# Kernel tuning notes

Measured on AMD Instinct MI355X. Metric: run time of the kernel, lower is better.

The kernel has to match this reference:

```python
import jax, jax.numpy as jnp
from jax import lax

D_MODEL = 1024
BATCH = 8
SEQ = 2048
DEPTH = 2
DEC_BATCH = 128
DEC_SEQ = 1

MIX_W = D_MODEL
RWKV_W = MIX_W // 2
CONV_W = MIX_W - RWKV_W
HEAD_SIZE = 64
N_RWKV_HEADS = RWKV_W // HEAD_SIZE
DECAY_LORA = 64
AAA_LORA = 64
MV_LORA = 32
GATE_LORA = 128
CONV_K = 3
N_MEM = 256
N_XHEADS = 4
XHEAD_DIM = D_MODEL // N_XHEADS
FFN_W = ((8 * D_MODEL // 3 + 127) // 128) * 128
FFN_K = 3
EPS = 1e-6
GN_EPS = HEAD_SIZE * 1e-5
RWKV_COLS = 3 * RWKV_W + DECAY_LORA + AAA_LORA + GATE_LORA
IN_COLS = RWKV_COLS + 3 * CONV_W
RWKV_SPLITS = (RWKV_W, 2 * RWKV_W, 3 * RWKV_W, 3 * RWKV_W + DECAY_LORA, 3 * RWKV_W + DECAY_LORA + AAA_LORA)


def rmsnorm(x, g):
    xf = x.astype(jnp.float32)
    y = xf * lax.rsqrt(jnp.mean(xf * xf, axis=-1, keepdims=True) + EPS)
    return (y * g.astype(jnp.float32)).astype(x.dtype)


def causal_dwconv(u, prev, w):
    K = w.shape[0]
    T = u.shape[1]
    ext = jnp.concatenate([prev.astype(u.dtype), u], axis=1)
    out = w[0] * ext[:, 0:T]
    for j in range(1, K):
        out = out + w[j] * ext[:, j:j + T]
    return out, ext[:, -(K - 1):]


def wkv_scan(S0, r, decay, k, v, a, b):
    def step(S, inp):
        r_t, d_t, k_t, v_t, a_t, b_t = inp
        Sa = jnp.einsum('bhvk,bhk->bhv', S, a_t)
        S = S * d_t[:, :, None, :] + Sa[..., :, None] * b_t[..., None, :] + v_t[..., :, None] * k_t[..., None, :]
        return S, jnp.einsum('bhvk,bhk->bhv', S, r_t)
    xs = tuple(jnp.swapaxes(t, 0, 1) for t in (r, decay, k, v, a, b))
    S, ys = lax.scan(step, S0, xs)
    return S, jnp.swapaxes(ys, 0, 1)


def rwkv7_group(p_cur, p_prev, S0, v_first, l, P):
    B, T, _ = p_cur.shape
    f32 = jnp.float32
    p_shift = jnp.concatenate([p_prev.astype(p_cur.dtype), p_cur[:, :-1]], axis=1)
    z = p_cur + (p_shift - p_cur) * P['mu_shift'][l]
    r, k, v, wl, al, gl = jnp.split(z, RWKV_SPLITS, axis=-1)
    w = -jax.nn.softplus(-(P['w0'][l] + jnp.tanh(wl) @ P['w2'][l]).astype(f32)) - 0.5
    decay = jnp.exp(-jnp.exp(w))
    a = jax.nn.sigmoid((P['a0'][l] + al @ P['a2'][l]).astype(f32))
    g = jax.nn.sigmoid(gl) @ P['g2'][l]
    if v_first is None:
        v_first = v
    else:
        vmix = jax.nn.sigmoid(P['v0'][l - 1] + (v @ P['v1'][l - 1]) @ P['v2'][l - 1])
        v = v + (v_first - v) * vmix
    hs = lambda t: t.reshape(B, T, N_RWKV_HEADS, HEAD_SIZE).astype(f32)
    ph = lambda t: t.reshape(N_RWKV_HEADS, HEAD_SIZE).astype(f32)
    r_h, k_h, v_h, a_h, d_h = hs(r), hs(k), hs(v), hs(a), hs(decay)
    kk = k_h * ph(P['k_k'][l])
    kk = kk / jnp.maximum(jnp.sqrt(jnp.sum(kk * kk, axis=-1, keepdims=True)), 1e-12)
    k_h = k_h * (1.0 + (a_h - 1.0) * ph(P['k_a'][l]))
    S, y = wkv_scan(S0.astype(f32), r_h, d_h, k_h, v_h, -kk, kk * a_h)
    mean = jnp.mean(y, axis=-1, keepdims=True)
    var = jnp.mean(jnp.square(y - mean), axis=-1, keepdims=True)
    y = (y - mean) * lax.rsqrt(var + GN_EPS) * ph(P['ln_x_w'][l]) + ph(P['ln_x_b'][l])
    y = y + jnp.sum(r_h * k_h * ph(P['r_k'][l]), axis=-1, keepdims=True) * v_h
    out = y.reshape(B, T, RWKV_W).astype(p_cur.dtype) * g
    return out, S, v_first


def layer(x, l, mem_k, mem_v, shift_prev, wkv_prev, conv_prev, ffn_prev, v_first, P):
    B, T, _ = x.shape
    xn = rmsnorm(x, P['norm_mix'][l])
    w_in = P['w_in'][l]
    proj = xn @ w_in
    p_rwkv, p_conv = proj[..., :RWKV_COLS], proj[..., RWKV_COLS:]
    p_prev = (shift_prev.astype(xn.dtype) @ w_in[:, :RWKV_COLS])[:, None, :]
    y_a, wkv_new, v_first = rwkv7_group(p_rwkv, p_prev, wkv_prev, v_first, l, P)
    gate_b, gate_c, h_in = jnp.split(p_conv, 3, axis=-1)
    conv_out, conv_new = causal_dwconv(gate_c * h_in, conv_prev, P['conv_w'][l])
    y_b = gate_b * conv_out
    x = x + jnp.concatenate([y_a, y_b], axis=-1) @ P['w_out'][l]
    xq = rmsnorm(x, P['norm_x'][l])
    q = (xq @ P['wq'][l]).reshape(B, T, N_XHEADS, XHEAD_DIM)
    s = jnp.einsum('bthd,bmhd->bhtm', q, mem_k.astype(q.dtype)).astype(jnp.float32) * (XHEAD_DIM ** -0.5)
    p = jax.nn.softmax(s, axis=-1).astype(x.dtype)
    o = jnp.einsum('bhtm,bmhd->bthd', p, mem_v.astype(x.dtype)).reshape(B, T, D_MODEL)
    x = x + o @ P['wo'][l]
    xf = rmsnorm(x, P['norm_ffn'][l])
    up = xf @ P['w_up'][l]
    upc, ffn_new = causal_dwconv(up, ffn_prev, P['ffn_conv_w'][l])
    u, gt = jnp.split(upc, 2, axis=-1)
    x = x + (jax.nn.silu(gt) * u) @ P['w_down'][l]
    return x, xn[:, -1], wkv_new, conv_new, ffn_new, v_first


def trunk(x, mem_k, mem_v, shift0, wkv0, conv0, ffn0, P):
    v_first = None
    shs, wks, cvs, ffs = [], [], [], []
    for l in range(DEPTH):
        x, sh, S, cs, fs, v_first = layer(x, l, mem_k[l], mem_v[l], shift0[l], wkv0[l], conv0[l], ffn0[l], v_first, P)
        shs.append(sh)
        wks.append(S)
        cvs.append(cs)
        ffs.append(fs)
    y = rmsnorm(x, P['norm_final'])
    return y, jnp.stack(shs), jnp.stack(wks), jnp.stack(cvs), jnp.stack(ffs)


def setup_inputs(seed: int = 0) -> dict:
    key = jax.random.key(seed)
    ks = iter(jax.random.split(key, 48))
    nrm = lambda shape, scale: jax.random.normal(next(ks), shape, jnp.float32) * scale
    L = DEPTH
    D = D_MODEL
    H, N = N_RWKV_HEADS, HEAD_SIZE
    d = {}
    d['x_prompt'] = nrm((BATCH, SEQ, D), 1.0)
    d['x_sample'] = nrm((DEC_BATCH, DEC_SEQ, D), 1.0)
    d['mem_prompt'] = nrm((BATCH, N_MEM, D), 1.0)
    d['state_shift'] = nrm((L, DEC_BATCH, D), 1.0)
    d['state_wkv'] = nrm((L, DEC_BATCH, H, N, N), 0.3)
    d['state_conv'] = nrm((L, DEC_BATCH, CONV_K - 1, CONV_W), 1.0)
    d['state_ffn'] = nrm((L, DEC_BATCH, FFN_K - 1, 2 * FFN_W), 1.0)
    d['cache_mem_k'] = nrm((L, DEC_BATCH, N_MEM, N_XHEADS, XHEAD_DIM), 1.0)
    d['cache_mem_v'] = nrm((L, DEC_BATCH, N_MEM, N_XHEADS, XHEAD_DIM), 1.0)
    d['norm_mix'] = 1.0 + nrm((L, D), 0.02)
    d['w_in'] = nrm((L, D, IN_COLS), D ** -0.5)
    d['mu_shift'] = jax.random.uniform(next(ks), (L, RWKV_COLS), jnp.float32)
    d['w0'] = jax.random.uniform(next(ks), (L, RWKV_W), jnp.float32, -2.0, 1.0)
    d['w2'] = nrm((L, DECAY_LORA, RWKV_W), 0.1)
    d['a0'] = nrm((L, RWKV_W), 0.1)
    d['a2'] = nrm((L, AAA_LORA, RWKV_W), 0.1)
    d['g2'] = nrm((L, GATE_LORA, RWKV_W), GATE_LORA ** -0.5)
    d['v0'] = nrm((L - 1, RWKV_W), 0.1)
    d['v1'] = nrm((L - 1, RWKV_W, MV_LORA), RWKV_W ** -0.5)
    d['v2'] = nrm((L - 1, MV_LORA, RWKV_W), 0.1)
    d['k_k'] = 0.85 + nrm((L, RWKV_W), 0.02)
    d['k_a'] = 1.0 + nrm((L, RWKV_W), 0.02)
    d['r_k'] = nrm((L, RWKV_W), 0.1)
    d['ln_x_w'] = 1.0 + nrm((L, RWKV_W), 0.02)
    d['ln_x_b'] = nrm((L, RWKV_W), 0.02)
    d['conv_w'] = nrm((L, CONV_K, CONV_W), CONV_K ** -0.5)
    d['w_out'] = nrm((L, MIX_W, D), MIX_W ** -0.5)
    d['norm_x'] = 1.0 + nrm((L, D), 0.02)
    d['norm_mem'] = 1.0 + nrm((L, D), 0.02)
    d['wq'] = nrm((L, D, D), D ** -0.5)
    d['wk'] = nrm((L, D, D), D ** -0.5)
    d['wv'] = nrm((L, D, D), D ** -0.5)
    d['wo'] = nrm((L, D, D), D ** -0.5)
    d['norm_ffn'] = 1.0 + nrm((L, D), 0.02)
    d['w_up'] = nrm((L, D, 2 * FFN_W), D ** -0.5)
    d['ffn_conv_w'] = nrm((L, FFN_K, 2 * FFN_W), FFN_K ** -0.5)
    d['w_down'] = nrm((L, FFN_W, D), FFN_W ** -0.5)
    d['norm_final'] = 1.0 + nrm((D,), 0.02)
    return d


def reference(x_prompt, x_sample, mem_prompt, state_shift, state_wkv, state_conv, state_ffn,
              cache_mem_k, cache_mem_v, norm_mix, w_in, mu_shift, w0, w2, a0, a2, g2, v0, v1, v2,
              k_k, k_a, r_k, ln_x_w, ln_x_b, conv_w, w_out, norm_x, norm_mem, wq, wk, wv, wo,
              norm_ffn, w_up, ffn_conv_w, w_down, norm_final):
    P = dict(norm_mix=norm_mix, w_in=w_in, mu_shift=mu_shift, w0=w0, w2=w2, a0=a0, a2=a2, g2=g2,
             v0=v0, v1=v1, v2=v2, k_k=k_k, k_a=k_a, r_k=r_k, ln_x_w=ln_x_w, ln_x_b=ln_x_b,
             conv_w=conv_w, w_out=w_out, norm_x=norm_x, wq=wq, wo=wo, norm_ffn=norm_ffn,
             w_up=w_up, ffn_conv_w=ffn_conv_w, w_down=w_down, norm_final=norm_final)
    Bp, Mp = mem_prompt.shape[0], mem_prompt.shape[1]
    mks, mvs = [], []
    for l in range(DEPTH):
        mn = rmsnorm(mem_prompt, norm_mem[l])
        mks.append((mn @ wk[l]).reshape(Bp, Mp, N_XHEADS, XHEAD_DIM))
        mvs.append((mn @ wv[l]).reshape(Bp, Mp, N_XHEADS, XHEAD_DIM))
    mem_k_p = jnp.stack(mks)
    mem_v_p = jnp.stack(mvs)
    dt = x_prompt.dtype
    shift0 = jnp.zeros((DEPTH, Bp, D_MODEL), dt)
    wkv0 = jnp.zeros((DEPTH, Bp, N_RWKV_HEADS, HEAD_SIZE, HEAD_SIZE), jnp.float32)
    conv0 = jnp.zeros((DEPTH, Bp, CONV_K - 1, CONV_W), dt)
    ffn0 = jnp.zeros((DEPTH, Bp, FFN_K - 1, 2 * FFN_W), dt)
    y_prompt, shift_p, wkv_p, conv_p, ffn_p = trunk(x_prompt, mem_k_p, mem_v_p, shift0, wkv0, conv0, ffn0, P)
    y_sample, shift_s, wkv_s, conv_s, ffn_s = trunk(x_sample, cache_mem_k, cache_mem_v, state_shift, state_wkv, state_conv, state_ffn, P)
    return (y_prompt, y_sample, shift_p, wkv_p, conv_p, ffn_p, mem_k_p, mem_v_p, shift_s, wkv_s, conv_s, ffn_s)
```

## Files before the change

### kernel.hip

```cpp
#include <hip/hip_runtime.h>
#include <hip/hip_cooperative_groups.h>
#include <cstdio>
#include <cstdint>
namespace cg = cooperative_groups;

#ifndef PH_MASK
#define PH_MASK 0xFFFFF
#endif
#define PHON(k) (((PH_MASK) >> (k)) & 1)
#ifndef REP_MASK
#define REP_MASK 0
#endif
#ifndef MK_PER_PHASE
#define MK_PER_PHASE 0
#endif

#define LAS __attribute__((address_space(3)))
typedef unsigned short bf16_t;
typedef short bf16x8 __attribute__((ext_vector_type(8)));
typedef float f32x4 __attribute__((ext_vector_type(4)));
typedef unsigned u32x4 __attribute__((ext_vector_type(4)));
typedef unsigned u32x2 __attribute__((ext_vector_type(2)));
#define LDS_WAIT() asm volatile("s_waitcnt lgkmcnt(0)" ::: "memory")

// ... 418 lines not shown
    for (int j = 0; j < 8; ++j) pf[j] = 0.f;
    if (prv) { const u32x4 p = *(const u32x4*)(prv + col); unpack8(p, pf); }
    const f32x4 m0 = *(const f32x4*)(mu + col), m1 = *(const f32x4*)(mu + col + 4);
#pragma unroll
    for (int j = 0; j < 4; ++j) { z[j] = cf[j] + (pf[j] - cf[j]) * m0[j]; z[4 + j] = cf[4 + j] + (pf[4 + j] - cf[4 + j]) * m1[j]; }
}

__device__ __forceinline__ float fsig(float x) { return __builtin_amdgcn_rcpf(1.f + __expf(-x)); }
__device__ __forceinline__ void mixw(u32x2 c, u32x2 p, const LAS float* mu, float* z) {
    const f32x4 m4 = *(const LAS f32x4*)mu;
    const float cf[4] = {bflo(c.x), bfhi(c.x), bflo(c.y), bfhi(c.y)}, pf[4] = {bflo(p.x), bfhi(p.x), bflo(p.y), bfhi(p.y)};
#pragma unroll
    for (int j = 0; j < 4; ++j) z[j] = cf[j] + (pf[j] - cf[j]) * m4[j];
}
__device__ __forceinline__ void prep_phase(LAS unsigned char* lds, const Args& a, int l, int tid, int lane, int wave, int gw) {
    unsigned char* ws = a.ws;
    const bf16_t* PROJ = (const bf16_t*)(ws + OFF_PROJ);
    const float* mu = a.in[I_MU] + l * 1792;
    if (gw < NB + NS) {
        const int row = gw < NB ? gw * 2048 + 2047 : MP + (gw - NB);
        float* dst = gw < NB ? a.out + O_SHP + (size_t)(l * NB + gw) * D : a.out + O_SHS + (size_t)(l * NS + (gw - NB)) * D;
        const float* X = (const float*)(ws + OFF_X) + (size_t)row * D;
        const float rs = rsqrtf(((const float*)(ws + OFF_SS))[3 * l * MROWS + row] * (1.f / 1024.f) + EPS);
#pragma unroll
        for (int j = 0; j < 4; ++j) { const f32x4 v = *(const f32x4*)(X + 4 * lane + 256 * j), gn = *(const f32x4*)(a.in[I_NMIX] + l * D + 4 * lane + 256 * j);
            *(f32x4*)(dst + 4 * lane + 256 * j) = v * rs * gn; }
    }
    LAS bf16_t* WL2 = (LAS bf16_t*)lds;
    LAS bf16_t* WLA = (LAS bf16_t*)(lds + 18432);
    LAS bf16_t* WLG = (LAS bf16_t*)(lds + 36864);
    LAS bf16_t* WLV = (LAS bf16_t*)(lds + 71680);
    LAS float* PAR = (LAS float*)(lds + 81920);
    LAS bf16_t* LA = (LAS bf16_t*)(lds + 88064);
    LAS bf16_t* LW = (LAS bf16_t*)(lds + 121856);
    const int hp = blockIdx.x & 3;
    {
        const bf16_t* W2T = (const bf16_t*)(ws + OFF_W2) + (size_t)l * 512 * 64 + (size_t)hp * 128 * 64;
        const bf16_t* A2T = (const bf16_t*)(ws + OFF_A2) + (size_t)l * 512 * 64 + (size_t)hp * 128 * 64;
        const bf16_t* G2T = (const bf16_t*)(ws + OFF_G2) + (size_t)l * 512 * 128 + (size_t)hp * 128 * 128;
        const bf16_t* V2T = (const bf16_t*)(ws + OFF_V2) + (size_t)hp * 128 * 32;
#pragma unroll
        for (int q = 0; q < 2; ++q) { const int i = tid + 512 * q, n = i >> 3, c = (i & 7) * 8;
            *(LAS u32x4*)(WL2 + n * 72 + c) = *(const u32x4*)(W2T + n * 64 + c); *(LAS u32x4*)(WLA + n * 72 + c) = *(const u32x4*)(A2T + n * 64 + c); }
#pragma unroll
        for (int q = 0; q < 4; ++q) { const int i = tid + 512 * q, n = i >> 4, c = (i & 15) * 8; *(LAS u32x4*)(WLG + n * 136 + c) = *(const u32x4*)(G2T + n * 128 + c); }
        { const int n = tid >> 2, c = (tid & 3) * 8; *(LAS u32x4*)(WLV + n * 40 + c) = *(const u32x4*)(V2T + n * 32 + c); }
        if (tid < 128) {
            const int ch = hp * 128 + tid;
            PAR[tid] = a.in[I_W0][l * 512 + ch]; PAR[128 + tid] = a.in[I_A0][l * 512 + ch]; PAR[256 + tid] = a.in[I_KK][l * 512 + ch]; PAR[384 + tid] = a.in[I_KA][l * 512 + ch];
            PAR[512 + tid] = a.in[I_RK][l * 512 + ch]; PAR[640 + tid] = l == 1 ? a.in[I_V0][ch] : 0.f; PAR[768 + tid] = mu[ch]; PAR[896 + tid] = mu[512 + ch]; PAR[1024 + tid] = mu[1024 + ch];
        }
    }
    float* SA = (float*)(ws + OFF_SA); float* SB = (float*)(ws + OFF_SB); float* SD = (float*)(ws + OFF_SD); float* SK = (float*)(ws + OFF_SK);
    float* SRD = (float*)(ws + OFF_SRD); float* GG = (float*)(ws + OFF_G); float* SV = (float*)(ws + (l == 0 ? OFF_SV0 : OFF_SV1));
    const float* SV0 = (const float*)(ws + OFF_SV0);
    float* SBR = (float*)(ws + OFF_SBR); float* SKR = (float*)(ws + OFF_SKR); float* RKR = (float*)(ws + OFF_RKR);
    const int mt = wave & 3, hh = wave >> 2, h = hp * 2 + hh, fr = lane & 15, fq = lane >> 4;
    constexpr int NTILE = MTOK / 64;
    for (int tile = blockIdx.x >> 2; tile < NTILE; tile += gridDim.x >> 2) {
        const int m0 = tile * 64;
        {
            u32x4 cu[4], pv[4];
#pragma unroll
            for (int q = 0; q < 4; ++q) {
                const int row = (tid >> 5) + 16 * q, ch = tid & 31, m = m0 + row;
                const bf16_t* prv = prev_row(PROJ, m);
                cu[q] = *(const u32x4*)(PROJ + (size_t)m * LDP + 1536 + ch * 8);
                pv[q] = prv ? *(const u32x4*)(prv + 1536 + ch * 8) : (u32x4){0u, 0u, 0u, 0u};
            }
            u32x2 vc = (u32x2){0u, 0u}, vp = vc;
            if (l == 1) {
                const int m = m0 + (tid >> 3), j4 = (tid & 7) * 4; const bf16_t* prv = prev_row(PROJ, m);
                vc = *(const u32x2*)(PROJ + (size_t)m * LDP + INC + j4); if (prv) vp = *(const u32x2*)(prv + INC + 32 + j4);
            }
            const int ch = tid & 31;
            const f32x4 m0v = *(const f32x4*)(mu + 1536 + ch * 8), m1v = *(const f32x4*)(mu + 1536 + ch * 8 + 4);
#pragma unroll
            for (int q = 0; q < 4; ++q) {
                const int row = (tid >> 5) + 16 * q;
                float cf[8], pf[8], z[8]; unpack8(cu[q], cf); unpack8(pv[q], pf);
#pragma unroll
                for (int j = 0; j < 4; ++j) { z[j] = cf[j] + (pf[j] - cf[j]) * m0v[j]; z[4 + j] = cf[4 + j] + (pf[4 + j] - cf[4 + j]) * m1v[j]; }
                if (ch < 8) {
#pragma unroll
                    for (int j = 0; j < 8; ++j) z[j] = 2.f * fsig(2.f * z[j]) - 1.f;
                } else if (ch >= 16) {
#pragma unroll
                    for (int j = 0; j < 8; ++j) z[j] = fsig(z[j]);
                }
                u32x4 w; w.x = pk2(z[0], z[1]); w.y = pk2(z[2], z[3]); w.z = pk2(z[4], z[5]); w.w = pk2(z[6], z[7]);
                *(LAS u32x4*)(LA + row * 264 + ch * 8) = w;
            }
            if (l == 1) {
                u32x2 w; w.x = pk2(bflo(vc.x) + bflo(vp.x), bfhi(vc.x) + bfhi(vp.x)); w.y = pk2(bflo(vc.y) + bflo(vp.y), bfhi(vc.y) + bfhi(vp.y));
                *(LAS u32x2*)(LW + (tid >> 3) * 40 + (tid & 7) * 4) = w;
            }
        }
        __syncthreads();
        const int m = m0 + mt * 16 + fr;
        const bf16_t* cur = PROJ + (size_t)m * LDP; const bf16_t* prv = prev_row(PROJ, m);
        u32x2 cR[4], cK[4], cV[4], pR[4], pK[4], pV[4]; f32x4 vf[4];
#pragma unroll
        for (int nt = 0; nt < 4; ++nt) {
            const int ch = h * 64 + nt * 16 + fq * 4;
            cR[nt] = *(const u32x2*)(cur + ch); cK[nt] = *(const u32x2*)(cur + 512 + ch); cV[nt] = *(const u32x2*)(cur + 1024 + ch);
            pR[nt] = (u32x2){0u, 0u}; pK[nt] = pR[nt]; pV[nt] = pR[nt];
            if (prv) { pR[nt] = *(const u32x2*)(prv + ch); pK[nt] = *(const u32x2*)(prv + 512 + ch); pV[nt] = *(const u32x2*)(prv + 1024 + ch); }
            vf[nt] = (f32x4){0.f, 0.f, 0.f, 0.f};
            if (l == 1) vf[nt] = *(const f32x4*)(SV0 + (size_t)m * 512 + ch);
        }
        float ssq = 0.f;
#pragma unroll
        for (int nt = 0; nt < 4; ++nt) {
            const int cl = hh * 64 + nt * 16 + fq * 4; float kz[4]; mixw(cK[nt], pK[nt], PAR + 896 + cl, kz);
            const f32x4 kk4 = *(const LAS f32x4*)(PAR + 256 + cl);
#pragma unroll
            for (int j = 0; j < 4; ++j) { const float kk = kz[j] * kk4[j]; ssq += kk * kk; }
        }
        ssq += __shfl_xor(ssq, 16); ssq += __shfl_xor(ssq, 32);
        const float inv = 1.f / fmaxf(sqrtf(ssq), 1e-12f);
        float br = 0.f, kr = 0.f, rkr = 0.f;
#pragma unroll
        for (int nt = 0; nt < 4; ++nt) {
            const int cl = hh * 64 + nt * 16 + fq * 4, ch = h * 64 + nt * 16 + fq * 4, nl = hh * 64 + nt * 16 + fr;
            f32x4 dl = (f32x4){0.f, 0.f, 0.f, 0.f}, al = dl, gl = dl, vm = dl;
            bf16x8 af[8];
#pragma unroll
            for (int ks = 0; ks < 8; ++ks) af[ks] = *(const LAS bf16x8*)(LA + (mt * 16 + fr) * 264 + ks * 32 + fq * 8);
            const bf16x8 avv = *(const LAS bf16x8*)(LW + (mt * 16 + fr) * 40 + fq * 8);
#pragma unroll
            for (int ks = 0; ks < 2; ++ks) {
                dl = __builtin_amdgcn_mfma_f32_16x16x32_bf16(*(const LAS bf16x8*)(WL2 + nl * 72 + ks * 32 + fq * 8), af[ks], dl, 0, 0, 0);
                al = __builtin_amdgcn_mfma_f32_16x16x32_bf16(*(const LAS bf16x8*)(WLA + nl * 72 + ks * 32 + fq * 8), af[2 + ks], al, 0, 0, 0);
            }
#pragma unroll
            for (int ks = 0; ks < 4; ++ks) gl = __builtin_amdgcn_mfma_f32_16x16x32_bf16(*(const LAS bf16x8*)(WLG + nl * 136 + ks * 32 + fq * 8), af[4 + ks], gl, 0, 0, 0);
            if (l == 1) vm = __builtin_amdgcn_mfma_f32_16x16x32_bf16(*(const LAS bf16x8*)(WLV + nl * 40 + fq * 8), avv, vm, 0, 0, 0);
            float rz[4], kz[4], vz[4];
            mixw(cR[nt], pR[nt], PAR + 768 + cl, rz); mixw(cK[nt], pK[nt], PAR + 896 + cl, kz); mixw(cV[nt], pV[nt], PAR + 1024 + cl, vz);
            const f32x4 w0 = *(const LAS f32x4*)(PAR + cl), a0 = *(const LAS f32x4*)(PAR + 128 + cl), kk4 = *(const LAS f32x4*)(PAR + 256 + cl);
            const f32x4 ka4 = *(const LAS f32x4*)(PAR + 384 + cl), rk4 = *(const LAS f32x4*)(PAR + 512 + cl), v04 = *(const LAS f32x4*)(PAR + 640 + cl);
            f32x4 oa, ob, od, ok, ord_, ov;
#pragma unroll
            for (int j = 0; j < 4; ++j) {
                const float dcy = __expf(-0.60653065971f * fsig(w0[j] + dl[j]));
                const float av_ = fsig(a0[j] + al[j]);
                float vj = vz[j];
                if (l == 1) { const float vmix = fsig(v04[j] + vm[j]); vj = vj + (vf[nt][j] - vj) * vmix; }
                const float kk = kz[j] * kk4[j] * inv, k2 = kz[j] * (1.f + (av_ - 1.f) * ka4[j]);
                oa[j] = -kk; ob[j] = kk * av_; od[j] = dcy; ok[j] = k2; ord_[j] = rz[j] * dcy; ov[j] = vj;
                br += ob[j] * rz[j]; kr += k2 * rz[j]; rkr += rz[j] * k2 * rk4[j];
            }
            const size_t o = (size_t)m * 512 + ch;
            *(f32x4*)(SA + o) = oa; *(f32x4*)(SB + o) = ob; *(f32x4*)(SD + o) = od; *(f32x4*)(SK + o) = ok; *(f32x4*)(SRD + o) = ord_; *(f32x4*)(SV + o) = ov; *(f32x4*)(GG + o) = gl;
            __builtin_amdgcn_sched_barrier(0);
        }
        br += __shfl_xor(br, 16); br += __shfl_xor(br, 32); kr += __shfl_xor(kr, 16); kr += __shfl_xor(kr, 32); rkr += __shfl_xor(rkr, 16); rkr += __shfl_xor(rkr, 32);
        if (fq == 0) { SBR[m * 8 + h] = br; SKR[m * 8 + h] = kr; RKR[m * 8 + h] = rkr; }
        __syncthreads();
    }
}

__device__ __forceinline__ void convB_token(const Args& a, int l, int m, int lane) {
    unsigned char* ws = a.ws;
    const bf16_t* __restrict__ PROJ = (const bf16_t*)(ws + OFF_PROJ);
    bf16_t* __restrict__ YAB = (bf16_t*)(ws + OFF_YAB);
    const int cb = lane * 8;
        const bf16_t* pr = PROJ + (size_t)m * LDP;
        float gb[8], gc[8], hi[8], u0[8], u1[8], u2[8];
        unpack8(*(const u32x4*)(pr + 1792 + cb), gb); unpack8(*(const u32x4*)(pr + 2304 + cb), gc); unpack8(*(const u32x4*)(pr + 2816 + cb), hi);
#pragma unroll
        for (int j = 0; j < 8; ++j) { u0[j] = gc[j] * hi[j]; u1[j] = 0.f; u2[j] = 0.f; }
        if (m < MP) {
            const int t = m & 2047;
            if (t >= 1) { unpack8(*(const u32x4*)(pr - LDP + 2304 + cb), gc); unpack8(*(const u32x4*)(pr - LDP + 2816 + cb), hi);
#pragma unroll
                for (int j = 0; j < 8; ++j) u1[j] = gc[j] * hi[j]; }
            if (t >= 2) { unpack8(*(const u32x4*)(pr - 2 * LDP + 2304 + cb), gc); unpack8(*(const u32x4*)(pr - 2 * LDP + 2816 + cb), hi);
#pragma unroll
                for (int j = 0; j < 8; ++j) u2[j] = gc[j] * hi[j]; }
            if (t >= 2046) { float* dst = a.out + O_CONVP + (size_t)((l * NB + (m >> 11)) * 2 + (t - 2046)) * 512 + cb;
                *(f32x4*)dst = (f32x4){u0[0], u0[1], u0[2], u0[3]}; *(f32x4*)(dst + 4) = (f32x4){u0[4], u0[5], u0[6], u0[7]}; }
        } else {
            const int i = m - MP; const float* sc = a.in[I_SCONV] + (size_t)(l * NS + i) * 2 * 512 + cb;
            const f32x4 a0 = *(const f32x4*)sc, a1 = *(const f32x4*)(sc + 4), b0 = *(const f32x4*)(sc + 512), b1 = *(const f32x4*)(sc + 516);
#pragma unroll
            for (int j = 0; j < 4; ++j) { u2[j] = a0[j]; u2[4 + j] = a1[j]; u1[j] = b0[j]; u1[4 + j] = b1[j]; }
            float* dst = a.out + O_CONVS + (size_t)(l * NS + i) * 2 * 512 + cb;
            *(f32x4*)dst = b0; *(f32x4*)(dst + 4) = b1;
            *(f32x4*)(dst + 512) = (f32x4){u0[0], u0[1], u0[2], u0[3]}; *(f32x4*)(dst + 516) = (f32x4){u0[4], u0[5], u0[6], u0[7]};
        }
        const float* cw = a.in[I_CONVW] + (size_t)l * 3 * 512 + cb;
        float ob[8];
#pragma unroll
        for (int j = 0; j < 8; ++j) ob[j] = gb[j] * (cw[j] * u2[j] + cw[512 + j] * u1[j] + cw[1024 + j] * u0[j]);
        u32x4 w2; w2.x = pk2(ob[0], ob[1]); w2.y = pk2(ob[2], ob[3]); w2.z = pk2(ob[4], ob[5]); w2.w = pk2(ob[6], ob[7]);
        *(u32x4*)(YAB + (size_t)m * 1024 + 512 + cb) = w2;
}

typedef float f32x2 __attribute__((ext_vector_type(2)));
__device__ __forceinline__ float scan_step(float (&s)[4], const f32x4 av, const f32x4 bv, const f32x4 dv, const f32x4 kv, const f32x4 rd, float vi, float br, float kr) {
    f32x2 s01 = (f32x2){s[0], s[1]}, s23 = (f32x2){s[2], s[3]};
    f32x2 t = s01 * (f32x2){av[0], av[1]}; t = __builtin_elementwise_fma(s23, (f32x2){av[2], av[3]}, t);
    f32x2 u = s01 * (f32x2){rd[0], rd[1]}; u = __builtin_elementwise_fma(s23, (f32x2){rd[2], rd[3]}, u);
    float pa = t.x + t.y, py = u.x + u.y;
    pa = red16(pa); py = red16(py);
    const f32x2 pav = (f32x2){pa, pa}, viv = (f32x2){vi, vi};
    f32x2 w01 = (f32x2){kv[0], kv[1]} * viv; w01 = __builtin_elementwise_fma((f32x2){bv[0], bv[1]}, pav, w01);
    f32x2 w23 = (f32x2){kv[2], kv[3]} * viv; w23 = __builtin_elementwise_fma((f32x2){bv[2], bv[3]}, pav, w23);
    s01 = __builtin_elementwise_fma(s01, (f32x2){dv[0], dv[1]}, w01);
    s23 = __builtin_elementwise_fma(s23, (f32x2){dv[2], dv[3]}, w23);
    s[0] = s01.x; s[1] = s01.y; s[2] = s23.x; s[3] = s23.y;
    return py + pa * br + vi * kr;
}

__device__ __forceinline__ void scan_phase(LAS unsigned char* lds, const Args& a, int l, int tid, int lane, int wave) {
    unsigned char* ws = a.ws;
    const float* SA = (const float*)(ws + OFF_SA); const float* SB = (const float*)(ws + OFF_SB); const float* SD = (const float*)(ws + OFF_SD); const float* SK = (const float*)(ws + OFF_SK);
    const float* SRD = (const float*)(ws + OFF_SRD); const float* SV = (const float*)(ws + (l == 0 ? OFF_SV0 : OFF_SV1));
    const float* SBR = (const float*)(ws + OFF_SBR); const float* SKR = (const float*)(ws + OFF_SKR);
    float* Y = (float*)(ws + OFF_Y);
    constexpr int TC = 32, CB = 5 * TC * 64 + TC * 16 + 2 * TC;
    LAS float* L = (LAS float*)lds;
    const int j4 = lane >> 4, c = lane & 15;
    for (int ci = blockIdx.x; ci < 256; ci += gridDim.x) {
        const int hc = ci >> 2, rg = ci & 3, b = hc >> 3, h = hc & 7;
        const int st = tid >> 4, c16 = tid & 15;
        const int rl = (wave & 3) * 4 + j4;
        float s[4] = {0.f, 0.f, 0.f, 0.f};
        f32x4 pa, pb, pd, pk, pr; float pv, ps = 0.f;
        {
            const size_t m = (size_t)b * 2048 + st; const size_t o = m * 512 + h * 64 + c16 * 4;
            pa = *(const f32x4*)(SA + o); pb = *(const f32x4*)(SB + o); pd = *(const f32x4*)(SD + o); pk = *(const f32x4*)(SK + o); pr = *(const f32x4*)(SRD + o);
            pv = SV[m * 512 + h * 64 + rg * 16 + c16];
            if (tid < 32) ps = SBR[((size_t)b * 2048 + tid) * 8 + h]; else if (tid < 64) ps = SKR[((size_t)b * 2048 + tid - 32) * 8 + h];
        }
        {
            LAS float* B0 = L;
            *(LAS f32x4*)(B0 + st * 64 + c16 * 4) = pa; *(LAS f32x4*)(B0 + 2048 + st * 64 + c16 * 4) = pb; *(LAS f32x4*)(B0 + 4096 + st * 64 + c16 * 4) = pd;
            *(LAS f32x4*)(B0 + 6144 + st * 64 + c16 * 4) = pk; *(LAS f32x4*)(B0 + 8192 + st * 64 + c16 * 4) = pr; B0[10240 + st * 16 + c16] = pv;
            if (tid < 64) B0[10752 + tid] = ps;
        }
        __syncthreads();
        for (int n = 0; n < TT / TC; ++n) {
            LAS float* Bc = L + (n & 1) * CB; LAS float* Bn = L + ((n + 1) & 1) * CB; LAS float* yb = L + 2 * CB + (n & 1) * 512;
            const bool more = n + 1 < TT / TC;
            if (more) {
                const size_t m = (size_t)b * 2048 + (n + 1) * TC + st; const size_t o = m * 512 + h * 64 + c16 * 4;
                pa = *(const f32x4*)(SA + o); pb = *(const f32x4*)(SB + o); pd = *(const f32x4*)(SD + o); pk = *(const f32x4*)(SK + o); pr = *(const f32x4*)(SRD + o);
                pv = SV[m * 512 + h * 64 + rg * 16 + c16];
                if (tid < 32) ps = SBR[((size_t)b * 2048 + (n + 1) * TC + tid) * 8 + h]; else if (tid < 64) ps = SKR[((size_t)b * 2048 + (n + 1) * TC + tid - 32) * 8 + h];
            }
            if (wave < 4) {
                LAS float* ybase = (c == 0) ? (yb + rl) : (L + 2 * CB + 1024 + lane);
                const LAS float* p0 = Bc + c * 4;
                f32x4 av = *(const LAS f32x4*)p0, bv = *(const LAS f32x4*)(p0 + 2048), dv = *(const LAS f32x4*)(p0 + 4096), kv = *(const LAS f32x4*)(p0 + 6144), rd = *(const LAS f32x4*)(p0 + 8192);
                float vi = Bc[10240 + rl], br = Bc[10752], kr = Bc[10784];
#pragma unroll 8
                for (int t = 0; t < TC; ++t) {
                    const int tn = (t + 1 < TC) ? t + 1 : t;
                    const LAS float* p = Bc + tn * 64 + c * 4;
                    const f32x4 av2 = *(const LAS f32x4*)p, bv2 = *(const LAS f32x4*)(p + 2048), dv2 = *(const LAS f32x4*)(p + 4096), kv2 = *(const LAS f32x4*)(p + 6144), rd2 = *(const LAS f32x4*)(p + 8192);
                    const float vi2 = Bc[10240 + tn * 16 + rl], br2 = Bc[10752 + tn], kr2 = Bc[10784 + tn];
                    const float y = scan_step(s, av, bv, dv, kv, rd, vi, br, kr);
                    ybase[t * 16] = y;
                    av = av2; bv = bv2; dv = dv2; kv = kv2; rd = rd2; vi = vi2; br = br2; kr = kr2;
                }
            }
            else {
                const int hw4 = wave - 4;
                if (l == 0 && n < 14) {
                    const int d = (blockIdx.x * 4 + hw4) + 1024 * n;
                    if (d < TR_DEFERRED) tr_deferred(a, ws, d, (LAS float*)(lds + 94208 + hw4 * 8448), lane);
                } else if (n >= 24 && n < 41) {
                    const int tt = (n - 24) * 4 + hw4;
                    int mB = -1;
                    if (tt < 64) mB = blockIdx.x * 64 + tt; else if (tt == 64 && blockIdx.x < NS) mB = MP + blockIdx.x;
                    if (mB >= 0) convB_token(a, l, mB, lane);
                } else if (n >= 20 && n < 24) {
                    const int q = blockIdx.x + gridDim.x * (n - 20);
                    if (q < NS * 8) {
                        const int i = q >> 3, hs = q & 7; const size_t ms = MP + i;
                        const size_t o = ms * 512 + hs * 64 + c * 4;
                        const f32x4 av = *(const f32x4*)(SA + o), bv = *(const f32x4*)(SB + o), dv = *(const f32x4*)(SD + o), kv = *(const f32x4*)(SK + o), rd = *(const f32x4*)(SRD + o);
                        const float br = SBR[ms * 8 + hs], kr = SKR[ms * 8 + hs];
                        f32x4 s4[4]; float vi[4];
#pragma unroll
                        for (int p4 = 0; p4 < 4; ++p4) {
                            const int row = p4 * 16 + hw4 * 4 + j4;
                            s4[p4] = *(const f32x4*)(a.in[I_SWKV] + ((size_t)((l * NS + i) * 8 + hs)) * 4096 + row * 64 + c * 4);
                            vi[p4] = SV[ms * 512 + hs * 64 + row];
                        }
#pragma unroll
                        for (int p4 = 0; p4 < 4; ++p4) {
                            const int row = p4 * 16 + hw4 * 4 + j4;
                            float ss_[4] = {s4[p4][0], s4[p4][1], s4[p4][2], s4[p4][3]};
                            const float y = scan_step(ss_, av, bv, dv, kv, rd, vi[p4], br, kr);
                            *(f32x4*)(a.out + O_WKVS + ((size_t)((l * NS + i) * 8 + hs)) * 4096 + row * 64 + c * 4) = (f32x4){ss_[0], ss_[1], ss_[2], ss_[3]};
                            if (c == 0) Y[ms * 512 + hs * 64 + row] = y;
                        }
                    }
                }
            }
            if (more) {
                *(LAS f32x4*)(Bn + st * 64 + c16 * 4) = pa; *(LAS f32x4*)(Bn + 2048 + st * 64 + c16 * 4) = pb; *(LAS f32x4*)(Bn + 4096 + st * 64 + c16 * 4) = pd;
                *(LAS f32x4*)(Bn + 6144 + st * 64 + c16 * 4) = pk; *(LAS f32x4*)(Bn + 8192 + st * 64 + c16 * 4) = pr; Bn[10240 + st * 16 + c16] = pv;
                if (tid < 64) Bn[10752 + tid] = ps;
            }
            __syncthreads();
            Y[((size_t)b * 2048 + n * TC + st) * 512 + h * 64 + rg * 16 + c16] = yb[st * 16 + c16];
        }
        if (wave < 4) {
            float* o = a.out + O_WKVP + ((size_t)((l * 8 + b) * 8 + h)) * 4096 + (rg * 16 + rl) * 64 + c * 4;
            *(f32x4*)o = (f32x4){s[0], s[1], s[2], s[3]};
        }
        __syncthreads();
    }
}

__device__ __forceinline__ void post_phase(const Args& a, int l, int lane, int gw, int NGW) {
    unsigned char* ws = a.ws;
    const bf16_t* __restrict__ PROJ = (const bf16_t*)(ws + OFF_PROJ);
    const float* __restrict__ Y = (const float*)(ws + OFF_Y); const float* __restrict__ SV = (const float*)(ws + (l == 0 ? OFF_SV0 : OFF_SV1)); const float* __restrict__ GG = (const float*)(ws + OFF_G);
    const float* __restrict__ RKR = (const float*)(ws + OFF_RKR);
    bf16_t* __restrict__ YAB = (bf16_t*)(ws + OFF_YAB);
    const int cb = lane * 8, h = lane >> 3;
#pragma unroll 4
    for (int m = gw; m < MTOK; m += NGW) {
        const size_t o = (size_t)m * 512 + cb;
        const f32x4 y0 = *(const f32x4*)(Y + o), y1 = *(const f32x4*)(Y + o + 4);
        float s = (y0[0] + y0[1]) + (y0[2] + y0[3]) + (y1[0] + y1[1]) + (y1[2] + y1[3]);
        s += __shfl_xor(s, 1); s += __shfl_xor(s, 2); s += __shfl_xor(s, 4);
        const float mean = s * (1.f / 64.f);
        const f32x4 d0 = y0 - mean, d1 = y1 - mean;
        float q = (d0[0] * d0[0] + d0[1] * d0[1]) + (d0[2] * d0[2] + d0[3] * d0[3]) + (d1[0] * d1[0] + d1[1] * d1[1]) + (d1[2] * d1[2] + d1[3] * d1[3]);
        q += __shfl_xor(q, 1); q += __shfl_xor(q, 2); q += __shfl_xor(q, 4);
        const float rstd = rsqrtf(q * (1.f / 64.f) + GN_EPS);
        const float rkr = RKR[m * 8 + h];
        const f32x4 v0 = *(const f32x4*)(SV + o), v1 = *(const f32x4*)(SV + o + 4), g0 = *(const f32x4*)(GG + o), g1 = *(const f32x4*)(GG + o + 4);
        const f32x4 lw0 = *(const f32x4*)(a.in[I_LNW] + l * 512 + cb), lw1 = *(const f32x4*)(a.in[I_LNW] + l * 512 + cb + 4);
        const f32x4 lb0 = *(const f32x4*)(a.in[I_LNB] + l * 512 + cb), lb1 = *(const f32x4*)(a.in[I_LNB] + l * 512 + cb + 4);
        const f32x4 r0 = (d0 * rstd * lw0 + lb0 + v0 * rkr) * g0, r1 = (d1 * rstd * lw1 + lb1 + v1 * rkr) * g1;
        u32x4 w; w.x = pk2(r0[0], r0[1]); w.y = pk2(r0[2], r0[3]); w.z = pk2(r1[0], r1[1]); w.w = pk2(r1[2], r1[3]);
        *(u32x4*)(YAB + (size_t)m * 1024 + cb) = w;
    }
    if (l + 1 < 2 && gw < NS) {
        bf16_t* XB = (bf16_t*)(ws + OFF_XB) + (size_t)(MTOK + gw) * D;
        const float* src = a.in[I_SSHIFT] + (size_t)((l + 1) * NS + gw) * D; const float* gn = a.in[I_NMIX] + (l + 1) * D;
#pragma unroll
        for (int j = 0; j < 4; ++j) { const f32x4 v = *(const f32x4*)(src + 4 * lane + 256 * j), g4 = *(const f32x4*)(gn + 4 * lane + 256 * j);
            u32x2 w; w.x = pk2(v[0] / g4[0], v[1] / g4[1]); w.y = pk2(v[2] / g4[2], v[3] / g4[3]); *(u32x2*)(XB + 4 * lane + 256 * j) = w; }
    }
}

__device__ __forceinline__ void lds_barrier() { asm volatile("s_waitcnt lgkmcnt(0)" ::: "memory"); __builtin_amdgcn_s_barrier(); asm volatile("" ::: "memory"); }
__device__ __forceinline__ void sample_attn(LAS unsigned char* lds, const Args& a, int l, int tid, int lane, int wave) {
    unsigned char* ws = a.ws;
    const bf16_t* Q = (const bf16_t*)(ws + OFF_Q); bf16_t* O = (bf16_t*)(ws + OFF_O);
    LAS float* sc = (LAS float*)lds;
    LAS float* part = sc + 256;
    int q = blockIdx.x;
    if (q >= NS * 4) return;
    f32x4 kx[8], kn[8], vx[8], vn[8];
    u32x2 qw;
    {
        const int i = q >> 2, h = q & 3;
        qw = *(const u32x2*)(Q + (size_t)(MP + i) * 1024 + h * 256 + lane * 4);
        const float* Kb = a.in[I_CK] + ((size_t)((l * NS + i) * 256) * 4 + h) * 256 + lane * 4;
#pragma unroll
        for (int e = 0; e < 8; ++e) kx[e] = __builtin_nontemporal_load((const f32x4*)(Kb + (size_t)(wave * 32 + e) * 1024));
    }
    for (; q < NS * 4; q += gridDim.x) {
        const int i = q >> 2, h = q & 3;
        const float q0 = bflo(qw.x), q1 = bfhi(qw.x), q2 = bflo(qw.y), q3 = bfhi(qw.y);
        const float* Kb = a.in[I_CK] + ((size_t)((l * NS + i) * 256) * 4 + h) * 256 + lane * 4;
        const float* Vb = a.in[I_CV] + ((size_t)((l * NS + i) * 256) * 4 + h) * 256 + lane * 4;
#pragma unroll
        for (int g8 = 0; g8 < 4; ++g8) {
            if (g8 < 3) {
#pragma unroll
                for (int e = 0; e < 8; ++e) kn[e] = __builtin_nontemporal_load((const f32x4*)(Kb + (size_t)(wave * 32 + (g8 + 1) * 8 + e) * 1024));
            } else {
#pragma unroll
                for (int e = 0; e < 8; ++e) vx[e] = __builtin_nontemporal_load((const f32x4*)(Vb + (size_t)(wave * 32 + e) * 1024));
            }
#pragma unroll
            for (int e = 0; e < 8; ++e) { float p = kx[e][0] * q0 + kx[e][1] * q1 + kx[e][2] * q2 + kx[e][3] * q3; p = wave_sum(p); if (lane == 0) sc[wave * 32 + g8 * 8 + e] = p; }
#pragma unroll
            for (int e = 0; e < 8; ++e) kx[e] = kn[e];
        }
        lds_barrier();
        if (wave == 0) {
            const f32x4 s4 = *(const LAS f32x4*)(sc + lane * 4);
            const float mx = wave_max(fmaxf(fmaxf(s4[0], s4[1]), fmaxf(s4[2], s4[3])));
            f32x4 e4; e4[0] = __expf(s4[0] - mx); e4[1] = __expf(s4[1] - mx); e4[2] = __expf(s4[2] - mx); e4[3] = __expf(s4[3] - mx);
            const float inv = 1.f / wave_sum((e4[0] + e4[1]) + (e4[2] + e4[3]));
            *(LAS f32x4*)(sc + lane * 4) = e4 * inv;
        }
        lds_barrier();
        f32x4 acc = (f32x4){0.f, 0.f, 0.f, 0.f};
        const int qn = q + gridDim.x;
#pragma unroll
        for (int g8 = 0; g8 < 4; ++g8) {
            if (g8 < 3) {
#pragma unroll
                for (int e = 0; e < 8; ++e) vn[e] = __builtin_nontemporal_load((const f32x4*)(Vb + (size_t)(wave * 32 + (g8 + 1) * 8 + e) * 1024));
            } else if (qn < NS * 4) {
                const int in_ = qn >> 2, hn = qn & 3;
                qw = *(const u32x2*)(Q + (size_t)(MP + in_) * 1024 + hn * 256 + lane * 4);
                const float* Kn = a.in[I_CK] + ((size_t)((l * NS + in_) * 256) * 4 + hn) * 256 + lane * 4;
#pragma unroll
                for (int e = 0; e < 8; ++e) kx[e] = __builtin_nontemporal_load((const f32x4*)(Kn + (size_t)(wave * 32 + e) * 1024));
            }
#pragma unroll
            for (int e = 0; e < 8; ++e) acc += vx[e] * sc[wave * 32 + g8 * 8 + e];
            if (g8 < 3) {
#pragma unroll
                for (int e = 0; e < 8; ++e) vx[e] = vn[e];
            }
        }
        *(LAS f32x4*)(part + wave * 256 + lane * 4) = acc;
        lds_barrier();
        if (tid < 256) {
            float s = 0.f;
#pragma unroll
            for (int w = 0; w < 8; ++w) s += part[w * 256 + tid];
            O[(size_t)(MP + i) * 1024 + h * 256 + tid] = (bf16_t)f2bf(s);
        }
        lds_barrier();
    }
}

__device__ __forceinline__ void ffnconv_phase(const Args& a, int l, int tid) {
    unsigned char* ws = a.ws;
    const bf16_t* __restrict__ UP = (const bf16_t*)(ws + OFF_UP); bf16_t* __restrict__ H = (bf16_t*)(ws + OFF_H);
    const float* __restrict__ cw = a.in[I_FCW] + (size_t)l * 3 * FW2;
    constexpr int CH = FW / 8;
    for (int rb = blockIdx.x; rb < MP / 64; rb += gridDim.x) {
        if (tid < CH) {
            const int c = tid * 8, r0 = rb * 64, t0 = r0 & 2047;
            float wu[3][8], wg[3][8];
#pragma unroll
            for (int k = 0; k < 3; ++k) {
                const f32x4 a0 = *(const f32x4*)(cw + k * FW2 + c), a1 = *(const f32x4*)(cw + k * FW2 + c + 4), b0 = *(const f32x4*)(cw + k * FW2 + FW + c), b1 = *(const f32x4*)(cw + k * FW2 + FW + c + 4);
#pragma unroll
                for (int j = 0; j < 4; ++j) { wu[k][j] = a0[j]; wu[k][4 + j] = a1[j]; wg[k][j] = b0[j]; wg[k][4 + j] = b1[j]; }
            }
            float u2[8], u1[8], g2[8], g1[8];
#pragma unroll
            for (int j = 0; j < 8; ++j) { u2[j] = 0.f; u1[j] = 0.f; g2[j] = 0.f; g1[j] = 0.f; }
            if (t0 >= 2) {
                const bf16_t* p = UP + (size_t)(r0 - 2) * FW2 + c;
                unpack8(*(const u32x4*)p, u2); unpack8(*(const u32x4*)(p + FW), g2); unpack8(*(const u32x4*)(p + FW2), u1); unpack8(*(const u32x4*)(p + FW2 + FW), g1);
            }
            const bf16_t* p = UP + (size_t)r0 * FW2 + c; bf16_t* hp = H + (size_t)r0 * FW + c;
#pragma unroll 1
            for (int r = 0; r < 64; r += 4) {
                u32x4 lu[4], lg[4];
#pragma unroll
                for (int e = 0; e < 4; ++e) { lu[e] = *(const u32x4*)(p + (size_t)(r + e) * FW2); lg[e] = *(const u32x4*)(p + (size_t)(r + e) * FW2 + FW); }
#pragma unroll
                for (int e = 0; e < 4; ++e) {
                    float u0[8], g0[8], hh[8]; unpack8(lu[e], u0); unpack8(lg[e], g0);
#pragma unroll
                    for (int j = 0; j < 8; ++j) {
                        const float uu = wu[0][j] * u2[j] + wu[1][j] * u1[j] + wu[2][j] * u0[j], gg = wg[0][j] * g2[j] + wg[1][j] * g1[j] + wg[2][j] * g0[j];
                        hh[j] = gg * __builtin_amdgcn_rcpf(1.f + __expf(-gg)) * uu;
                        u2[j] = u1[j]; u1[j] = u0[j]; g2[j] = g1[j]; g1[j] = g0[j];
                    }
                    u32x4 w; w.x = cvt_pk_bf16(hh[0], hh[1]); w.y = cvt_pk_bf16(hh[2], hh[3]); w.z = cvt_pk_bf16(hh[4], hh[5]); w.w = cvt_pk_bf16(hh[6], hh[7]);
                    *(u32x4*)(hp + (size_t)(r + e) * FW) = w;
                }
            }
        }
    }
    for (int it = blockIdx.x * 512 + tid; it < NS * CH; it += gridDim.x * 512) {
        const int i = it / CH, c = (it % CH) * 8, m = MP + i;
        const bf16_t* r0 = UP + (size_t)m * FW2;
        float u[8], g[8], t0[8], t1[8];
        unpack8(*(const u32x4*)(r0 + c), t0); unpack8(*(const u32x4*)(r0 + FW + c), t1);
        const float* sf = a.in[I_SFFN] + (size_t)(l * NS + i) * 2 * FW2;
        float* dst = a.out + O_FFNS + (size_t)(l * NS + i) * 2 * FW2;
        float hh[8];
#pragma unroll
        for (int q = 0; q < 2; ++q) {
            const int cc = c + 4 * q;
            const f32x4 p0u = *(const f32x4*)(sf + cc), p0g = *(const f32x4*)(sf + FW + cc), p1u = *(const f32x4*)(sf + FW2 + cc), p1g = *(const f32x4*)(sf + FW2 + FW + cc);
            const f32x4 w0u = *(const f32x4*)(cw + cc), w1u = *(const f32x4*)(cw + FW2 + cc), w2u = *(const f32x4*)(cw + 2 * FW2 + cc);
            const f32x4 w0g = *(const f32x4*)(cw + FW + cc), w1g = *(const f32x4*)(cw + FW2 + FW + cc), w2g = *(const f32x4*)(cw + 2 * FW2 + FW + cc);
            *(f32x4*)(dst + cc) = p1u; *(f32x4*)(dst + FW + cc) = p1g;
#pragma unroll
            for (int j = 0; j < 4; ++j) {
                u[4 * q + j] = w2u[j] * t0[4 * q + j] + w0u[j] * p0u[j] + w1u[j] * p1u[j]; g[4 * q + j] = w2g[j] * t1[4 * q + j] + w0g[j] * p0g[j] + w1g[j] * p1g[j];
                hh[4 * q + j] = g[4 * q + j] * sigmoidf_(g[4 * q + j]) * u[4 * q + j];
            }
        }
        u32x4 w; w.x = pk2(hh[0], hh[1]); w.y = pk2(hh[2], hh[3]); w.z = pk2(hh[4], hh[5]); w.w = pk2(hh[6], hh[7]);
        *(u32x4*)(H + (size_t)m * FW + c) = w;
    }
}

__device__ __forceinline__ void final_phase(const Args& a, int lane, int gw, int NGW) {
    unsigned char* ws = a.ws;
    const float* __restrict__ X = (const float*)(ws + OFF_X); const float* __restrict__ SS = (const float*)(ws + OFF_SS) + (size_t)6 * MROWS;
    float* __restrict__ outp = a.out;
#pragma unroll 4
    for (int m = gw; m < MTOK; m += NGW) {
        const float rs = rsqrtf(SS[m] * (1.f / 1024.f) + EPS);
        float* __restrict__ dst = m < MP ? outp + O_YP + (size_t)m * D : outp + O_YS + (size_t)(m - MP) * D;
#pragma unroll
        for (int j = 0; j < 4; ++j) { const f32x4 v = *(const f32x4*)(X + (size_t)m * D + 4 * lane + 256 * j), gn = *(const f32x4*)(a.in[I_NFIN] + 4 * lane + 256 * j);
            *(f32x4*)(dst + 4 * lane + 256 * j) = v * rs * gn; }
    }
}

__device__ __forceinline__ void skinny_gemm(LAS unsigned char* lds, const bf16_t* __restrict__ A, int lda, const bf16_t* __restrict__ Wt, int K, int mode, float* X, bf16_t* O, float* ssn, const float* ss, int lane, int wave) {
    LAS f32x4* part = (LAS f32x4*)lds;
    for (int item = blockIdx.x; item < 256; item += gridDim.x) {
        const int n0 = (item & 63) * 16, r0 = MP + (item >> 6) * 32, fr = lane & 15, fq = lane >> 4;
        const bf16_t* ap = A + (size_t)(r0 + fr) * lda + fq * 8;
        const bf16_t* bp = Wt + (size_t)(n0 + fr) * K + fq * 8;
        f32x4 acc0 = (f32x4){0.f, 0.f, 0.f, 0.f}, acc1 = acc0;
#pragma unroll 4
        for (int ks = wave; ks < K / 32; ks += 8) {
            const bf16x8 bf = *(const bf16x8*)(bp + ks * 32), a0 = *(const bf16x8*)(ap + ks * 32), a1 = *(const bf16x8*)(ap + (size_t)16 * lda + ks * 32);
            acc0 = __builtin_amdgcn_mfma_f32_16x16x32_bf16(bf, a0, acc0, 0, 0, 0);
            acc1 = __builtin_amdgcn_mfma_f32_16x16x32_bf16(bf, a1, acc1, 0, 0, 0);
        }
        part[(wave * 2 + 0) * 64 + lane] = acc0; part[(wave * 2 + 1) * 64 + lane] = acc1;
        __syncthreads();
        if (wave < 2) {
            f32x4 acc = part[wave * 64 + lane];
#pragma unroll
            for (int w = 1; w < 8; ++w) acc += part[(w * 2 + wave) * 64 + lane];
            const int row = r0 + wave * 16 + fr, col = n0 + fq * 4;
            const size_t idx = (size_t)row * 1024 + col;
            if (mode == 1) {
                const f32x4 x = *(const f32x4*)(X + idx) + acc;
                *(f32x4*)(X + idx) = x;
                u32x2 w; w.x = cvt_pk_bf16(x[0], x[1]); w.y = cvt_pk_bf16(x[2], x[3]); *(u32x2*)(O + idx) = w;
                float sq = (x[0] * x[0] + x[1] * x[1]) + (x[2] * x[2] + x[3] * x[3]);
                sq += __shfl_xor(sq, 16); sq += __shfl_xor(sq, 32);
                if (fq == 0) atomicAdd(ssn + row, sq);
            } else {
                const float rs = rsqrtf(ss[row] * (1.f / 1024.f) + EPS);
                u32x2 w; w.x = cvt_pk_bf16(acc[0] * rs, acc[1] * rs); w.y = cvt_pk_bf16(acc[2] * rs, acc[3] * rs); *(u32x2*)(O + idx) = w;
            }
        }
        __syncthreads();
    }
}

#define XB_TMO      128
#define XB_XCNT(j)  (256  + 64 * (j))
#define XB_XSUB(j)  (1280 + 64 * (j))
#define XB_XGEN(j)  (2304 + 64 * (j))
#define XB_TOP      3328
#define XB_TOPGEN   3392
#define XCD_BAR_WORDS 3456
#define XB_SPIN_CAP (1u << 22)
__device__ __forceinline__ unsigned xb_ld(unsigned* p)              { return __hip_atomic_load(p, __ATOMIC_RELAXED, __HIP_MEMORY_SCOPE_AGENT); }
__device__ __forceinline__ unsigned xb_add(unsigned* p, unsigned v) { return __hip_atomic_fetch_add(p, v, __ATOMIC_RELAXED, __HIP_MEMORY_SCOPE_AGENT); }
__device__ __forceinline__ unsigned xb_xcc_id() { return (unsigned)__builtin_amdgcn_s_getreg((3 << 11) | 20) & 0xFu; }
#define XB_SPIN(cond, bar) do { unsigned _sp = 0; while (cond) { __builtin_amdgcn_s_sleep(1); \
    if ((++_sp & 255u) == 0u) { if (xb_ld(&(bar)[XB_TMO])) break; if (_sp > XB_SPIN_CAP) { atomicAdd(&(bar)[XB_TMO], 1u); break; } } } } while (0)
struct XcdBarrier { unsigned* bar; unsigned x; volatile LAS unsigned* st; };
__device__ __forceinline__ XcdBarrier xcd_barrier_post(unsigned* bar, volatile LAS unsigned* st) {
    XcdBarrier b; b.bar = bar; b.x = xb_xcc_id(); b.st = st;
    if (threadIdx.x == 0) (void)xb_add(&bar[XB_XCNT(b.x)], 1u);
    return b;
}
__device__ __forceinline__ void xcd_barrier_complete(unsigned* bar, unsigned x, unsigned& nloc, unsigned& nx) {
    const unsigned G = gridDim.x * gridDim.y * gridDim.z;
    unsigned sum, cnt, mine, sp = 0u;
    for (;;) {
        sum = 0u; cnt = 0u; mine = 0u;
#pragma unroll
        for (unsigned j = 0; j < 16; ++j) { const unsigned c = xb_ld(&bar[XB_XCNT(j)]); sum += c; cnt += (c > 0u) ? 1u : 0u; mine = (j == x) ? c : mine; }
        if (sum == G) break;
        __builtin_amdgcn_s_sleep(1);
        if ((++sp & 255u) == 0u) { if (xb_ld(&bar[XB_TMO])) break; if (sp > XB_SPIN_CAP) { atomicAdd(&bar[XB_TMO], 1u); break; } }
    }
// ... 154 lines not shown
```

Baseline: 2.568 ms.

## Store output gate in bf16 and simplify sample cross-attention prefetch

The RWKV output-gate tensor GG is now written and read as packed bf16 instead of fp32, which halves its workspace traffic between the projection phase and the GroupNorm/output phase. Separately, sample_attn drops its cross-iteration software pipelining. It no longer preloads the next query's K rows and the first V rows during the current step, and it uses plain __syncthreads instead of the custom lgkmcnt barrier. This cuts live registers but exposes load latency at the start of each K and V pass. The bf16 gate also adds a small rounding error.

```diff
diff --git a/kernel.hip b/kernel.hip
--- a/kernel.hip
+++ b/kernel.hip
@@ -594,7 +594,7 @@
                 br += ob[j] * rz[j]; kr += k2 * rz[j]; rkr += rz[j] * k2 * rk4[j];
             }
             const size_t o = (size_t)m * 512 + ch;
-            *(f32x4*)(SA + o) = oa; *(f32x4*)(SB + o) = ob; *(f32x4*)(SD + o) = od; *(f32x4*)(SK + o) = ok; *(f32x4*)(SRD + o) = ord_; *(f32x4*)(SV + o) = ov; *(f32x4*)(GG + o) = gl;
+            *(f32x4*)(SA + o) = oa; *(f32x4*)(SB + o) = ob; *(f32x4*)(SD + o) = od; *(f32x4*)(SK + o) = ok; *(f32x4*)(SRD + o) = ord_; *(f32x4*)(SV + o) = ov; { u32x2 gw2; gw2.x = cvt_pk_bf16(gl[0], gl[1]); gw2.y = cvt_pk_bf16(gl[2], gl[3]); *(u32x2*)((bf16_t*)GG + o) = gw2; }
             __builtin_amdgcn_sched_barrier(0);
         }
         br += __shfl_xor(br, 16); br += __shfl_xor(br, 32); kr += __shfl_xor(kr, 16); kr += __shfl_xor(kr, 32); rkr += __shfl_xor(rkr, 16); rkr += __shfl_xor(rkr, 32);
@@ -779,7 +779,7 @@
         q += __shfl_xor(q, 1); q += __shfl_xor(q, 2); q += __shfl_xor(q, 4);
         const float rstd = rsqrtf(q * (1.f / 64.f) + GN_EPS);
         const float rkr = RKR[m * 8 + h];
-        const f32x4 v0 = *(const f32x4*)(SV + o), v1 = *(const f32x4*)(SV + o + 4), g0 = *(const f32x4*)(GG + o), g1 = *(const f32x4*)(GG + o + 4);
+        const f32x4 v0 = *(const f32x4*)(SV + o), v1 = *(const f32x4*)(SV + o + 4); f32x4 g0, g1; { const u32x4 gq = *(const u32x4*)((const bf16_t*)GG + o); g0 = (f32x4){bflo(gq.x), bfhi(gq.x), bflo(gq.y), bfhi(gq.y)}; g1 = (f32x4){bflo(gq.z), bfhi(gq.z), bflo(gq.w), bfhi(gq.w)}; }
         const f32x4 lw0 = *(const f32x4*)(a.in[I_LNW] + l * 512 + cb), lw1 = *(const f32x4*)(a.in[I_LNW] + l * 512 + cb + 4);
         const f32x4 lb0 = *(const f32x4*)(a.in[I_LNB] + l * 512 + cb), lb1 = *(const f32x4*)(a.in[I_LNB] + l * 512 + cb + 4);
         const f32x4 r0 = (d0 * rstd * lw0 + lb0 + v0 * rkr) * g0, r1 = (d1 * rstd * lw1 + lb1 + v1 * rkr) * g1;
@@ -795,43 +795,34 @@
     }
 }
 
-__device__ __forceinline__ void lds_barrier() { asm volatile("s_waitcnt lgkmcnt(0)" ::: "memory"); __builtin_amdgcn_s_barrier(); asm volatile("" ::: "memory"); }
 __device__ __forceinline__ void sample_attn(LAS unsigned char* lds, const Args& a, int l, int tid, int lane, int wave) {
     unsigned char* ws = a.ws;
     const bf16_t* Q = (const bf16_t*)(ws + OFF_Q); bf16_t* O = (bf16_t*)(ws + OFF_O);
     LAS float* sc = (LAS float*)lds;
     LAS float* part = sc + 256;
-    int q = blockIdx.x;
-    if (q >= NS * 4) return;
-    f32x4 kx[8], kn[8], vx[8], vn[8];
-    u32x2 qw;
-    {
+    for (int q = blockIdx.x; q < NS * 4; q += gridDim.x) {
         const int i = q >> 2, h = q & 3;
-        qw = *(const u32x2*)(Q + (size_t)(MP + i) * 1024 + h * 256 + lane * 4);
-        const float* Kb = a.in[I_CK] + ((size_t)((l * NS + i) * 256) * 4 + h) * 256 + lane * 4;
-#pragma unroll
-        for (int e = 0; e < 8; ++e) kx[e] = __builtin_nontemporal_load((const f32x4*)(Kb + (size_t)(wave * 32 + e) * 1024));
-    }
-    for (; q < NS * 4; q += gridDim.x) {
-        const int i = q >> 2, h = q & 3;
+        const u32x2 qw = *(const u32x2*)(Q + (size_t)(MP + i) * 1024 + h * 256 + lane * 4);
         const float q0 = bflo(qw.x), q1 = bfhi(qw.x), q2 = bflo(qw.y), q3 = bfhi(qw.y);
         const float* Kb = a.in[I_CK] + ((size_t)((l * NS + i) * 256) * 4 + h) * 256 + lane * 4;
         const float* Vb = a.in[I_CV] + ((size_t)((l * NS + i) * 256) * 4 + h) * 256 + lane * 4;
-#pragma unroll
-        for (int g8 = 0; g8 < 4; ++g8) {
-            if (g8 < 3) {
-#pragma unroll
-                for (int e = 0; e < 8; ++e) kn[e] = __builtin_nontemporal_load((const f32x4*)(Kb + (size_t)(wave * 32 + (g8 + 1) * 8 + e) * 1024));
-            } else {
-#pragma unroll
-                for (int e = 0; e < 8; ++e) vx[e] = __builtin_nontemporal_load((const f32x4*)(Vb + (size_t)(wave * 32 + e) * 1024));
-            }
-#pragma unroll
-            for (int e = 0; e < 8; ++e) { float p = kx[e][0] * q0 + kx[e][1] * q1 + kx[e][2] * q2 + kx[e][3] * q3; p = wave_sum(p); if (lane == 0) sc[wave * 32 + g8 * 8 + e] = p; }
-#pragma unroll
-            for (int e = 0; e < 8; ++e) kx[e] = kn[e];
-        }
-        lds_barrier();
+        {
+            f32x4 kx[8], kn[8];
+#pragma unroll
+            for (int e = 0; e < 8; ++e) kx[e] = __builtin_nontemporal_load((const f32x4*)(Kb + (size_t)(wave * 32 + e) * 1024));
+#pragma unroll
+            for (int g8 = 0; g8 < 4; ++g8) {
+                if (g8 < 3) {
+#pragma unroll
+                    for (int e = 0; e < 8; ++e) kn[e] = __builtin_nontemporal_load((const f32x4*)(Kb + (size_t)(wave * 32 + (g8 + 1) * 8 + e) * 1024));
+                }
+#pragma unroll
+                for (int e = 0; e < 8; ++e) { float p = kx[e][0] * q0 + kx[e][1] * q1 + kx[e][2] * q2 + kx[e][3] * q3; p = wave_sum(p); if (lane == 0) sc[wave * 32 + g8 * 8 + e] = p; }
+#pragma unroll
+                for (int e = 0; e < 8; ++e) kx[e] = kn[e];
+            }
+        }
+        __syncthreads();
         if (wave == 0) {
             const f32x4 s4 = *(const LAS f32x4*)(sc + lane * 4);
             const float mx = wave_max(fmaxf(fmaxf(s4[0], s4[1]), fmaxf(s4[2], s4[3])));
@@ -839,37 +830,33 @@
             const float inv = 1.f / wave_sum((e4[0] + e4[1]) + (e4[2] + e4[3]));
             *(LAS f32x4*)(sc + lane * 4) = e4 * inv;
         }
-        lds_barrier();
+        __syncthreads();
         f32x4 acc = (f32x4){0.f, 0.f, 0.f, 0.f};
-        const int qn = q + gridDim.x;
-#pragma unroll
-        for (int g8 = 0; g8 < 4; ++g8) {
-            if (g8 < 3) {
-#pragma unroll
-                for (int e = 0; e < 8; ++e) vn[e] = __builtin_nontemporal_load((const f32x4*)(Vb + (size_t)(wave * 32 + (g8 + 1) * 8 + e) * 1024));
-            } else if (qn < NS * 4) {
-                const int in_ = qn >> 2, hn = qn & 3;
-                qw = *(const u32x2*)(Q + (size_t)(MP + in_) * 1024 + hn * 256 + lane * 4);
-                const float* Kn = a.in[I_CK] + ((size_t)((l * NS + in_) * 256) * 4 + hn) * 256 + lane * 4;
-#pragma unroll
-                for (int e = 0; e < 8; ++e) kx[e] = __builtin_nontemporal_load((const f32x4*)(Kn + (size_t)(wave * 32 + e) * 1024));
-            }
-#pragma unroll
-            for (int e = 0; e < 8; ++e) acc += vx[e] * sc[wave * 32 + g8 * 8 + e];
-            if (g8 < 3) {
+        {
+            f32x4 vx[8], vn[8];
+#pragma unroll
+            for (int e = 0; e < 8; ++e) vx[e] = __builtin_nontemporal_load((const f32x4*)(Vb + (size_t)(wave * 32 + e) * 1024));
+#pragma unroll
+            for (int g8 = 0; g8 < 4; ++g8) {
+                if (g8 < 3) {
+#pragma unroll
+                    for (int e = 0; e < 8; ++e) vn[e] = __builtin_nontemporal_load((const f32x4*)(Vb + (size_t)(wave * 32 + (g8 + 1) * 8 + e) * 1024));
+                }
+#pragma unroll
+                for (int e = 0; e < 8; ++e) acc += vx[e] * sc[wave * 32 + g8 * 8 + e];
 #pragma unroll
                 for (int e = 0; e < 8; ++e) vx[e] = vn[e];
             }
         }
         *(LAS f32x4*)(part + wave * 256 + lane * 4) = acc;
-        lds_barrier();
+        __syncthreads();
         if (tid < 256) {
             float s = 0.f;
 #pragma unroll
             for (int w = 0; w < 8; ++w) s += part[w * 256 + tid];
             O[(size_t)(MP + i) * 1024 + h * 256 + tid] = (bf16_t)f2bf(s);
         }
-        lds_barrier();
+        __syncthreads();
     }
 }
 
```

Result: no change. 2.561 ms (-0.3%).
